# Optimization experiments

Measured on AMD Instinct MI355X. Metric: run time of the kernel, lower is better.

The kernel has to match this reference:

```python
import math
import jax, jax.numpy as jnp
from jax import lax
import numpy as np

D_MODEL = 2048
BATCH = 32
SEQ = 256
DEPTH = 4
DEC_BATCH = 8
DEC_SEQ = 2048
PAST_LEN = 256

GRID_W = 64
BLOCK = 128
EPS = 1e-6
NEG_INF = -1e30
RET_HEADS = 4
RET_DK = 128
RET_DV = 128
RET_WIDTH = RET_HEADS * RET_DV
LRU_WIDTH = 512
LRU_BLOCKS = 4
LRU_BLOCK_DIM = LRU_WIDTH // LRU_BLOCKS
CONV_W = 4
CONV_LEFT = 2
LRU_C = 8.0
ATT_Q_HEADS = 4
ATT_KV_HEADS = 2
ATT_GROUP = ATT_Q_HEADS // ATT_KV_HEADS
HEAD_DIM = 128
WINDOW = 128
ROPE_BASE = 10000.0
SSM_WIDTH = 512
SSM_GROUP = 16
SSM_GROUPS = SSM_WIDTH // SSM_GROUP
SSM_STATE = 64
N_BRANCH = 4
BRANCH_WIDTH = 512
D_FF = 4 * D_MODEL
IN_SIZES = (RET_WIDTH, RET_WIDTH, RET_WIDTH, RET_WIDTH, LRU_WIDTH, LRU_WIDTH,
            ATT_Q_HEADS * HEAD_DIM, ATT_KV_HEADS * HEAD_DIM, ATT_KV_HEADS * HEAD_DIM,
            SSM_WIDTH, N_BRANCH * D_MODEL)
IN_TOTAL = 4 * RET_WIDTH + 2 * LRU_WIDTH + (ATT_Q_HEADS + 2 * ATT_KV_HEADS) * HEAD_DIM + SSM_WIDTH + N_BRANCH * D_MODEL


def rms_norm(x, g):
    xf = x.astype(jnp.float32)
    y = xf * lax.rsqrt(jnp.mean(xf * xf, axis=-1, keepdims=True) + EPS)
    return (y * g.astype(jnp.float32)).astype(x.dtype)


def linear_scan(a, b, h0):
    b = b.at[:, 0].add(a[:, 0] * h0)
    def comb(l, r):
        return (l[0] * r[0], r[0] * l[1] + r[1])
    _, h = lax.associative_scan(comb, (a, b), axis=1)
    return h


def retention_scan(q, k, v, log_gamma, s0):
    B_, L = q.shape[:2]
    n = L // BLOCK
    qc = q.reshape(B_, n, BLOCK, RET_HEADS, RET_DK)
    kc = k.reshape(B_, n, BLOCK, RET_HEADS, RET_DK)
    vc = v.reshape(B_, n, BLOCK, RET_HEADS, RET_DV)
    idx = jnp.arange(BLOCK, dtype=jnp.float32)
    rel = idx[:, None] - idx[None, :]
    decay = jnp.where(rel >= 0, jnp.exp(jnp.maximum(rel, 0.0)[None] * log_gamma[:, None, None]), 0.0)
    scores = jnp.einsum('bnihd,bnjhd->bnhij', qc, kc) * decay
    intra = jnp.einsum('bnhij,bnjhe->bnihe', scores, vc)
    w_end = jnp.exp((BLOCK - 1 - idx)[:, None] * log_gamma[None, :])
    kv = jnp.einsum('bnjhd,bnjhe->bnhde', kc * w_end[..., None], vc)
    chunk_decay = jnp.exp(BLOCK * log_gamma)[:, None, None]
    def step(s, kv_n):
        return chunk_decay * s + kv_n, s
    s_last, s_in = lax.scan(step, s0, jnp.moveaxis(kv, 1, 0))
    w_in = jnp.exp((idx + 1)[:, None] * log_gamma[None, :])
    cross = jnp.einsum('bnihd,bnhde->bnihe', qc * w_in[..., None], jnp.moveaxis(s_in, 0, 1))
    return (intra + cross).reshape(B_, L, RET_HEADS, RET_DV), s_last


def retention(q, k, v, g, decay_logit, gn_gain, s0):
    B_, L, _ = q.shape
    f32 = jnp.float32
    q = q.astype(f32).reshape(B_, L, RET_HEADS, RET_DK) * RET_DK ** -0.5
    k = k.astype(f32).reshape(B_, L, RET_HEADS, RET_DK)
    v = v.astype(f32).reshape(B_, L, RET_HEADS, RET_DV)
    log_gamma = -jax.nn.softplus(-decay_logit.astype(f32))
    o_f, s_f = retention_scan(q, k, v, log_gamma[0], s0[:, 0])
    o_b, s_b = retention_scan(jnp.flip(q, 1), jnp.flip(k, 1), jnp.flip(v, 1), log_gamma[1], s0[:, 1])
    o = o_f + jnp.flip(o_b, 1)
    mu = jnp.mean(o, axis=-1, keepdims=True)
    var = jnp.mean(jnp.square(o - mu), axis=-1, keepdims=True)
    o = ((o - mu) * lax.rsqrt(var + EPS)).reshape(B_, L, RET_WIDTH) * gn_gain.astype(f32)
    return jax.nn.silu(g.astype(f32)) * o, jnp.stack([s_f, s_b], axis=1)


def centred_conv(x, w, b):
    L = x.shape[1]
    xp = jnp.pad(x, ((0, 0), (CONV_LEFT, CONV_W - 1 - CONV_LEFT), (0, 0)))
    return sum(xp[:, j:j + L] * w[j] for j in range(CONV_W)) + b


def rglru_scan(x, w_a, b_a, w_x, b_x, lam, h0):
    B_, L, _ = x.shape
    xb = x.reshape(B_, L, LRU_BLOCKS, LRU_BLOCK_DIM)
    r = jax.nn.sigmoid(jnp.einsum('blnd,nde->blne', xb, w_a).reshape(B_, L, LRU_WIDTH) + b_a)
    i = jax.nn.sigmoid(jnp.einsum('blnd,nde->blne', xb, w_x).reshape(B_, L, LRU_WIDTH) + b_x)
    log_a = -LRU_C * r * jax.nn.softplus(-lam.astype(jnp.float32))
    a = jnp.exp(log_a)
    b = jnp.sqrt(-jnp.expm1(2.0 * log_a)) * (i * x)
    return linear_scan(a, b, h0)


def rglru_mixer(x, gate, p, s0):
    xc = centred_conv(x, p['lru_conv_w'], p['lru_conv_b']).astype(jnp.float32)
    outs, finals = [], []
    for d in range(2):
        xd = xc if d == 0 else jnp.flip(xc, 1)
        h = rglru_scan(xd, p['lru_wa'][d], p['lru_ba'][d], p['lru_wx'][d], p['lru_bx'][d], p['lru_lambda'][d], s0[:, d])
        finals.append(h[:, -1])
        outs.append(h if d == 0 else jnp.flip(h, 1))
    y = jax.nn.gelu(gate.astype(jnp.float32)) * (outs[0] + outs[1])
    return y, jnp.stack(finals, axis=1)


def axial_rope(x):
    L = x.shape[1]
    t = jnp.arange(L)
    row = (t // GRID_W).astype(jnp.float32)
    col = (t % GRID_W).astype(jnp.float32)
    n_pairs = HEAD_DIM // 4
    freqs = ROPE_BASE ** (-jnp.arange(n_pairs, dtype=jnp.float32) / n_pairs)
    ang = jnp.concatenate([row[:, None] * freqs, col[:, None] * freqs], axis=-1)
    cos = jnp.cos(ang)[None, :, None, :].astype(x.dtype)
    sin = jnp.sin(ang)[None, :, None, :].astype(x.dtype)
    x1, x2 = x[..., :HEAD_DIM // 2], x[..., HEAD_DIM // 2:]
    return jnp.concatenate([x1 * cos - x2 * sin, x2 * cos + x1 * sin], axis=-1)


def sink_attend(q, k, v, sink, mask):
    s = jnp.einsum('bqkgd,bskd->bkgqs', q, k).astype(jnp.float32) * HEAD_DIM ** -0.5
    if mask is not None:
        s = jnp.where(mask, s, NEG_INF)
    snk = sink.astype(jnp.float32)[None, :, :, None, None]
    m = jnp.maximum(jnp.max(s, axis=-1, keepdims=True), snk)
    pr = jnp.exp(s - m)
    denom = jnp.sum(pr, axis=-1, keepdims=True) + jnp.exp(snk - m)
    return jnp.einsum('bkgqs,bskd->bqkgd', (pr / denom).astype(v.dtype), v)


def context_attention(q, k, v, sink):
    B_, L = q.shape[:2]
    n = L // BLOCK
    qb = jnp.moveaxis(q.reshape(B_, n, BLOCK, ATT_KV_HEADS, ATT_GROUP, HEAD_DIM), 1, 0)
    snk = sink.reshape(ATT_KV_HEADS, ATT_GROUP)
    out = lax.map(lambda qi: sink_attend(qi, k, v, snk, None), qb)
    return jnp.moveaxis(out, 0, 1).reshape(B_, L, ATT_Q_HEADS * HEAD_DIM)


def latent_attention(q, k, v, ck, cv, sink):
    B_, L = q.shape[:2]
    n = L // BLOCK
    P = ck.shape[1]
    qg = q.reshape(B_, L, ATT_KV_HEADS, ATT_GROUP, HEAD_DIM)
    pad = ((0, 0), (BLOCK, BLOCK), (0, 0), (0, 0))
    kp, vp = jnp.pad(k, pad), jnp.pad(v, pad)
    snk = sink.reshape(ATT_KV_HEADS, ATT_GROUP)
    off = jnp.arange(BLOCK)[:, None] - jnp.arange(3 * BLOCK)[None, :] + BLOCK
    ctx_mask = jnp.ones((BLOCK, P), dtype=bool)
    def blk(i):
        start = i * BLOCK
        qi = lax.dynamic_slice_in_dim(qg, start, BLOCK, axis=1)
        ki = lax.dynamic_slice_in_dim(kp, start, 3 * BLOCK, axis=1)
        vi = lax.dynamic_slice_in_dim(vp, start, 3 * BLOCK, axis=1)
        kpos = start - BLOCK + jnp.arange(3 * BLOCK)
        band = (jnp.abs(off) <= WINDOW) & ((kpos >= 0) & (kpos < L))[None, :]
        mask = jnp.concatenate([band, ctx_mask], axis=1)
        return sink_attend(qi, jnp.concatenate([ki, ck], axis=1), jnp.concatenate([vi, cv], axis=1), snk, mask)
    out = lax.map(blk, jnp.arange(n))
    return jnp.moveaxis(out, 0, 1).reshape(B_, L, ATT_Q_HEADS * HEAD_DIM)


def s5_scan(u, a_re, a_im, log_dt, b_re, b_im, c_re, c_im, h0):
    f32 = jnp.float32
    B_, L, _ = u.shape
    lam = lax.complex(a_re.astype(f32), a_im.astype(f32))
    dt = jnp.exp(log_dt.astype(f32))[:, None]
    a_bar = jnp.exp(lam * dt)
    b_bar = ((a_bar - 1.0) / lam)[..., None] * lax.complex(b_re.astype(f32), b_im.astype(f32))
    ug = u.reshape(B_, L, SSM_GROUPS, SSM_GROUP).astype(jnp.complex64)
    bu = jnp.einsum('blgc,gpc->blgp', ug, b_bar)
    a_seq = jnp.broadcast_to(a_bar, (1, L, SSM_GROUPS, SSM_STATE))
    h = linear_scan(a_seq, bu, h0)
    y = jnp.einsum('blgp,gcp->blgc', h, lax.complex(c_re.astype(f32), c_im.astype(f32))).real
    return y.reshape(B_, L, SSM_WIDTH), h[:, -1]


def s5_mixer(u, p, s0):
    f32 = jnp.float32
    uf = u.astype(f32)
    outs, finals = [], []
    for d in range(2):
        ud = uf if d == 0 else jnp.flip(uf, 1)
        y, hl = s5_scan(ud, p['ssm_a_re'][d], p['ssm_a_im'][d], p['ssm_log_dt'][d], p['ssm_b_re'][d],
                        p['ssm_b_im'][d], p['ssm_c_re'][d], p['ssm_c_im'][d], s0[:, d])
        finals.append(hl)
        outs.append(y if d == 0 else jnp.flip(y, 1))
    y = jax.nn.gelu(outs[0] + outs[1] + p['ssm_d'].astype(f32) * uf)
    out = y * jax.nn.sigmoid(y @ p['ssm_w_glu'].astype(f32) + p['ssm_b_glu'].astype(f32))
    return out, jnp.stack(finals, axis=1)


def token_mixers(h, p, ctx_cache):
    f32 = jnp.float32
    B_, L, _ = h.shape
    is_ctx = ctx_cache is None
    offs = [int(o) for o in np.cumsum(IN_SIZES)[:-1]]
    rq, rk, rv, rg, lx, lgate, aq, ak, av, su, gates = jnp.split(h @ p['w_in'], offs, axis=-1)
    if is_ctx:
        s_ret0 = jnp.zeros((B_, 2, RET_HEADS, RET_DK, RET_DV), f32)
# ... rest of the reference not shown
```

## Files before the change

### kernel.hip

```cpp
#include <hip/hip_runtime.h>
#include <cstdio>
#include <cstdint>

#define LAS __attribute__((address_space(3)))
typedef unsigned short bf16_t;
typedef short bf16x8 __attribute__((ext_vector_type(8)));
typedef short s16x4 __attribute__((ext_vector_type(4)));
typedef float f32x4 __attribute__((ext_vector_type(4)));
typedef float f32x2 __attribute__((ext_vector_type(2)));
typedef unsigned u32x4 __attribute__((ext_vector_type(4)));
typedef unsigned u32x2 __attribute__((ext_vector_type(2)));

namespace pg8 {
constexpr int BM = 256, BK = 64, HALF = 128, HTB = HALF * BK * 2, STAGE_BYTES = 8 * HTB, NXCD = 8, WGM = 8;
__host__ __device__ __forceinline__ int lds_byte(int r, int c) { const int st = (r >> 4) * 2 + (c >> 5), rr = r & 15, cc = c & 31, ob = rr * 64 + cc * 2; return st * 1024 + (ob ^ (((ob >> 9) & 1) << 5)); }
__host__ __device__ __forceinline__ void stage_rc(int b, int& R, int& C) { const int st = b / 1024, sb = b % 1024, swz = sb ^ (((sb >> 9) & 1) << 5); R = (st >> 1) * 16 + swz / 64; C = (st & 1) * 32 + (swz % 64) / 2; }
__host__ __device__ __forceinline__ int perm32(int rho) { const int n = rho >> 4, i = rho & 15; return 8 * (i >> 2) + 4 * n + (i & 3); }
struct Unit { int pm, pn; };
struct Gemm { const bf16_t* A; const bf16_t* Bt; int M, N, K, lda, ldb, a_grp, a_gstride; };
struct StaticOrder {
    int nM, nN, nwg, G, c;
    __host__ __device__ void init(int M, int N, int G_, int c_) { nM = M / BM; nN = N / BM; nwg = nM * nN; G = G_; c = c_; }
    __host__ __device__ bool next(int i, Unit& u) const {
        const long L = (long)i * G + c; if (L >= nwg) return false;
// ... 240 lines not shown
#pragma unroll
        for (int ai = 0; ai < 2; ++ai)
#pragma unroll
            for (int m = 0; m < 4; ++m) { bf16_t* rowp = O + (size_t)(row0 + ai * 128 + m * 16) * ldc + col0;
#pragma unroll
                for (int bj = 0; bj < 2; ++bj) { f32x4 v0 = acc[ai][bj][m][0], v1 = acc[ai][bj][m][1];
                    if (relu2) {
#pragma unroll
                        for (int j = 0; j < 4; ++j) { const float a = fmaxf(v0[j], 0.f), b = fmaxf(v1[j], 0.f); v0[j] = a * a; v1[j] = b * b; } }
                    u32x4 w; w.x = pk2(v0[0], v0[1]); w.y = pk2(v0[2], v0[3]); w.z = pk2(v1[0], v1[1]); w.w = pk2(v1[2], v1[3]);
                    *(u32x4*)(rowp + bj * 128) = w; } }
    }
};
struct EpiResid {
    static constexpr bool PERM = false;
    float* X; const float* gmod;
    __device__ __forceinline__ void operator()(const f32x4 (&acc)[2][2][4][2], const pg8::Unit& u, int wr, int wc, int fr, int fq) const {
        const int row0 = u.pm * 256 + wr * 64 + fr, col0 = u.pn * 256 + wc * 32 + 4 * fq;
        const float* gp = gmod + (size_t)mod_row(u.pm) * 12288 + col0;
        f32x4 gv[2][2];
#pragma unroll
        for (int bj = 0; bj < 2; ++bj)
#pragma unroll
            for (int n = 0; n < 2; ++n) gv[bj][n] = *(const f32x4*)(gp + bj * 128 + n * 16);
#pragma unroll
        for (int ai = 0; ai < 2; ++ai)
#pragma unroll
            for (int m = 0; m < 4; ++m) { float* rowp = X + (size_t)(row0 + ai * 128 + m * 16) * D + col0;
#pragma unroll
                for (int bj = 0; bj < 2; ++bj)
#pragma unroll
                    for (int n = 0; n < 2; ++n) { f32x4* p = (f32x4*)(rowp + bj * 128 + n * 16); *p = *p + gv[bj][n] * acc[ai][bj][m][n]; } }
    }
};
struct EpiGate {
    static constexpr bool PERM = false;
    const bf16_t* P; bf16_t* MG;
    __device__ __forceinline__ void operator()(const f32x4 (&acc)[2][2][4][2], const pg8::Unit& u, int wr, int wc, int fr, int fq) const {
        const int row0 = u.pm * 256 + wr * 64 + fr, ch0 = u.pn * 64 + wc * 16 + 4 * fq;
#pragma unroll
        for (int ai = 0; ai < 2; ++ai)
#pragma unroll
            for (int m = 0; m < 4; ++m) { const size_t row = (size_t)(row0 + ai * 128 + m * 16);
                f32x4 s = (f32x4){0.f, 0.f, 0.f, 0.f};
#pragma unroll
                for (int b = 0; b < 4; ++b) { const u32x2 pw = *(const u32x2*)(P + row * 8192 + b * 2048 + ch0); const f32x4 a = acc[ai][b >> 1][m][b & 1];
                    s[0] += sigmoidf_(a[0]) * bflo(pw.x); s[1] += sigmoidf_(a[1]) * bfhi(pw.x); s[2] += sigmoidf_(a[2]) * bflo(pw.y); s[3] += sigmoidf_(a[3]) * bfhi(pw.y); }
// ... 41 lines not shown
#pragma unroll
                    for (int e = 0; e < 8; ++e) o[e] = yv[e] * sigmoidf_(acc[ai][bj][m][e >> 2][e & 3] + bg[col + e]);
                    u32x4 w; w.x = pk2(o[0], o[1]); w.y = pk2(o[2], o[3]); w.z = pk2(o[4], o[5]); w.w = pk2(o[6], o[7]);
                    *(u32x4*)(O + row * D + 1536 + col) = w; } }
    }
};

template <int MODE> __device__ __forceinline__ int src_col(int n_out, int coloff) {
    if (MODE == 0) return coloff + n_out;
    const int pn = n_out >> 8, c = n_out & 255, b = 2 * (c >> 7) + ((c >> 4) & 1), chl = 16 * ((c >> 5) & 3) + (c & 15);
    return coloff + b * 2048 + pn * 64 + chl;
}
template <int MODE> __device__ __forceinline__ void tr_item(const float* W, int ldsrc, int coloff, int K, bf16_t* WT, int row_off, int nblk, LAS float* scr, int item, int lane) {
    const int kb = item / nblk, nb = item % nblk, k0 = 64 * kb, n0 = 32 * nb;
    const int col = src_col<MODE>(n0 + (lane & 31), coloff);
#pragma unroll 8
    for (int i = 0; i < 32; ++i) { const int kk = 2 * i + (lane >> 5); scr[kk * 33 + (lane & 31)] = W[(size_t)(k0 + kk) * ldsrc + col]; }
    asm volatile("s_waitcnt lgkmcnt(0)" ::: "memory");
    const int c = lane & 7;
#pragma unroll
    for (int j = 0; j < 4; ++j) { const int n = (lane >> 3) + 8 * j; const LAS float* s = scr + (8 * c) * 33 + n;
        u32x4 o; o.x = pk2(s[0 * 33], s[1 * 33]); o.y = pk2(s[2 * 33], s[3 * 33]); o.z = pk2(s[4 * 33], s[5 * 33]); o.w = pk2(s[6 * 33], s[7 * 33]);
        *(u32x4*)(WT + (size_t)(row_off + n0 + n) * K + k0 + 8 * c) = o; }
    asm volatile("s_waitcnt lgkmcnt(0)" ::: "memory");
}
__device__ __forceinline__ void prologue_weights(tab_t in, unsigned char* ws, LAS unsigned char* lds, int gw, int NGW, int wave, int lane) {
    LAS float* scr = (LAS float*)(lds + wave * 16384);
    constexpr int I1 = 32 * 144, I2 = 32 * 256, I3 = 8 * 64, I4 = 32 * 64, I5 = 32 * 256, I6 = 128 * 64, I7 = 8 * 16;
    constexpr int PER = I1 + I2 + 4 * I3 + I4 + I5 + I6 + I7;
    for (int it = gw; it < DEPTH * PER; it += NGW) {
        const int l = it / PER; int r = it % PER;
// ... 17 lines not shown
        *(u32x4*)(WL + ((size_t)l * 2048 + rr) * 512 + kc * 8) = o;
    }
}
__device__ __forceinline__ void prologue_mod(tab_t in, unsigned char* ws, LAS unsigned char* lds, int bid, int G, int tid, int wave, int lane) {
    LAS float* sc = (LAS float*)lds;
    LAS float* red = (LAS float*)(lds + 73728);
    for (int i = tid; i < 9 * 2048; i += 512) { const int r = i >> 11, k = i & 2047; const float v = r == 0 ? in[I_CCTX][k] : in[I_C][(r - 1) * 2048 + k]; sc[i] = siluf_(v); }
    __syncthreads();
    float* MOD = (float*)(ws + WS_MOD);
    for (int it = bid; it < DEPTH * 192; it += G) {
        const int l = it / 192, cb = it % 192, col = cb * 64 + lane, kbase = wave * 256;
        const float* w = in[I_WMOD] + ((size_t)l * 2048 + kbase) * 12288 + col;
        float acc[9];
#pragma unroll
        for (int r = 0; r < 9; ++r) acc[r] = 0.f;
        for (int k = 0; k < 256; k += 4) {
            const float w0 = w[(size_t)k * 12288], w1 = w[(size_t)(k + 1) * 12288], w2 = w[(size_t)(k + 2) * 12288], w3 = w[(size_t)(k + 3) * 12288];
#pragma unroll
            for (int r = 0; r < 9; ++r) { const f32x4 s4 = *(const LAS f32x4*)(sc + r * 2048 + kbase + k); acc[r] += s4[0] * w0 + s4[1] * w1 + s4[2] * w2 + s4[3] * w3; }
        }
#pragma unroll
        for (int r = 0; r < 9; ++r) red[(wave * 9 + r) * 64 + lane] = acc[r];
        __syncthreads();
        for (int i = tid; i < 576; i += 512) { const int r = i >> 6, cl = i & 63; float s = in[I_BMOD][l * 12288 + cb * 64 + cl];
#pragma unroll
            for (int w8 = 0; w8 < 8; ++w8) s += red[(w8 * 9 + r) * 64 + cl];
            MOD[(size_t)(l * 9 + r) * 12288 + cb * 64 + cl] = s; }
        __syncthreads();
    }
}
// ... 228 lines not shown
            oacc[mt] = mfma16(frag_tr(Vs, 288, 4 * G4, 16 + 4 * G4, 16 * mt, lane), pf0, oacc[mt]);
            oacc[mt] = mfma16(frag_tr(Vs, 288, 32 + 4 * G4, 48 + 4 * G4, 16 * mt, lane), pf1, oacc[mt]); }
    }
    lsum += __shfl_xor(lsum, 16); lsum += __shfl_xor(lsum, 32);
    const float inv = 1.0f / lsum;
    bf16_t* op = O + (rbase + qb * 64 + qq) * D + 1024 + head * 128 + 4 * G4;
#pragma unroll
    for (int mt = 0; mt < 8; ++mt) { u32x2 w; w.x = pk2(oacc[mt][0] * inv, oacc[mt][1] * inv); w.y = pk2(oacc[mt][2] * inv, oacc[mt][3] * inv); *(u32x2*)(op + 16 * mt) = w; }
}
__device__ __forceinline__ void m2_ssm_scan(const float* BU, bf16_t* HS, const float* A16l, const float* sre, const float* sim, float* out, int l, int item, int tid) {
    const int seq = item >> 3, g = (item & 7) * 4 + (tid >> 7), c = tid & 127, dir = c >> 6, p = c & 63;
    const bool lat = seq >= 32; const int chunk0 = lat ? 512 + (seq - 32) * 128 : seq * 16, N = lat ? 128 : 16;
    const float ar = A16l[((dir * 32 + g) * 64 + p) * 2], ai = A16l[((dir * 32 + g) * 64 + p) * 2 + 1];
    float hr = 0.f, hi = 0.f;
    if (lat) { const size_t ix = ((size_t)(((seq - 32) * 4 + l) * 2 + dir) * 32 + g) * 64 + p; hr = sre[ix]; hi = sim[ix]; }
    for (int st = 0; st < N; ++st) { const int chunk = chunk0 + (dir == 0 ? st : N - 1 - st);
        bf16_t* hp = HS + ((size_t)chunk * 32 + g) * 256 + dir * 128 + p; hp[0] = (bf16_t)(pk2(hr, 0.f) & 0xffffu); hp[64] = (bf16_t)(pk2(hi, 0.f) & 0xffffu);
        const float* bp = BU + ((size_t)g * NCHUNK16 + chunk) * 256 + dir * 128 + p; const float br = bp[0], bi = bp[64];
        const float nr = ar * hr - ai * hi + br, ni = ar * hi + ai * hr + bi; hr = nr; hi = ni; }
    if (!lat) { const size_t ix = ((size_t)((seq * 4 + l) * 2 + dir) * 32 + g) * 64 + p; out[O_NSRE + ix] = hr; out[O_NSIM + ix] = hi; }
}
__device__ __forceinline__ void m2_ret_scan(const float* KV, bf16_t* SIN, const float* sret, const float* decl, float* out, int l, int gtid, int NT) {
    for (int idx = gtid; idx < 40 * 4 * 2 * 128 * 32; idx += NT) {
        const int dk4 = (idx & 31) * 4, dv = (idx >> 5) & 127, dir = (idx >> 12) & 1, hh = (idx >> 13) & 3, seq = idx >> 15;
        const bool lat = seq >= 32; const int c0 = lat ? 64 + (seq - 32) * 16 : seq * 2, N = lat ? 16 : 2;
        const float g128 = __builtin_amdgcn_exp2f(128.0f * ret_log2gamma(decl[dir * 4 + hh]));
        f32x4 S = (f32x4){0.f, 0.f, 0.f, 0.f};
        if (lat) { const float* sp = sret + ((size_t)((((seq - 32) * 4 + l) * 2 + dir) * 4 + hh) * 128 + dk4) * 128 + dv; S = (f32x4){sp[0], sp[128], sp[256], sp[384]}; }
        for (int st = 0; st < N; ++st) { const int cn = c0 + (dir == 0 ? st : N - 1 - st); const size_t off = (size_t)((cn * 4 + hh) * 2 + dir) * 16384 + (size_t)dv * 128 + dk4;
            u32x2 w; w.x = pk2(S[0], S[1]); w.y = pk2(S[2], S[3]); *(u32x2*)(SIN + off) = w;
            S = S * g128 + *(const f32x4*)(KV + off); }
        if (!lat) { float* op = out + O_NRET + ((size_t)(((seq * 4 + l) * 2 + dir) * 4 + hh) * 128 + dk4) * 128 + dv; op[0] = S[0]; op[128] = S[1]; op[256] = S[2]; op[384] = S[3]; }
    }
}

__device__ __forceinline__ void m3_lru_scan(const bf16_t* LA, const bf16_t* LB, float* HF, const bf16_t* PROJ, bf16_t* O, const float* slru, float* out, LAS unsigned char* lds, int l, int task, int wave, int lane) {
    const bool lat = task >= 256; const int seq = lat ? 32 + ((task - 256) >> 3) : task >> 3, cg = task & 7;
    const size_t rbase = lat ? (size_t)MCTX + (size_t)(seq - 32) * 2048 : (size_t)seq * 256; const int T = lat ? 256 : 32;
    const int ch = cg * 64 + lane, seg = wave;
    LAS float* sA = (LAS float*)lds;
    LAS float* sH = sA + 1024;
    float As = 0.f, hf = 0.f, Ab = 0.f, hb = 0.f;
    { const bf16_t* pa = LA + (rbase + (size_t)seg * T) * 1024 + ch; const bf16_t* pb = LB + (rbase + (size_t)seg * T) * 1024 + ch;
#pragma unroll 8
      for (int t = 0; t < T; ++t) { const float la = bf2f(pa[(size_t)t * 1024]), lb = bf2f(pb[(size_t)t * 1024]); hf = __builtin_amdgcn_exp2f(la) * hf + lb; As += la; }
#pragma unroll 8
      for (int t = T - 1; t >= 0; --t) { const float la = bf2f(pa[(size_t)t * 1024 + 512]), lb = bf2f(pb[(size_t)t * 1024 + 512]); hb = __builtin_amdgcn_exp2f(la) * hb + lb; Ab += la; } }
    __syncthreads();
    sA[seg * 64 + lane] = As; sH[seg * 64 + lane] = hf; sA[512 + seg * 64 + lane] = Ab; sH[512 + seg * 64 + lane] = hb;
    __syncthreads();
    float hinf = 0.f, hinb = 0.f;
    if (lat) { hinf = slru[(size_t)(((seq - 32) * 4 + l) * 2 + 0) * 512 + ch]; hinb = slru[(size_t)(((seq - 32) * 4 + l) * 2 + 1) * 512 + ch]; }
    for (int s = 0; s < seg; ++s) hinf = __builtin_amdgcn_exp2f(sA[s * 64 + lane]) * hinf + sH[s * 64 + lane];
    for (int s = 7; s > seg; --s) hinb = __builtin_amdgcn_exp2f(sA[512 + s * 64 + lane]) * hinb + sH[512 + s * 64 + lane];
    { const bf16_t* pa = LA + (rbase + (size_t)seg * T) * 1024 + ch; const bf16_t* pb = LB + (rbase + (size_t)seg * T) * 1024 + ch; float* ph = HF + (rbase + (size_t)seg * T) * 512 + ch;
      float h = hinf;
#pragma unroll 8
      for (int t = 0; t < T; ++t) { const float la = bf2f(pa[(size_t)t * 1024]), lb = bf2f(pb[(size_t)t * 1024]); h = __builtin_amdgcn_exp2f(la) * h + lb; ph[(size_t)t * 512] = h; }
      if (!lat && seg == 7) out[O_NLRU + (size_t)((seq * 4 + l) * 2 + 0) * 512 + ch] = h;
      asm volatile("s_waitcnt vmcnt(0)" ::: "memory");
      __syncthreads();
      h = hinb;
      const bf16_t* pg = PROJ + (rbase + (size_t)seg * T) * NPROJ + C_LG + ch; bf16_t* po = O + (rbase + (size_t)seg * T) * D + 512 + ch;
#pragma unroll 8
      for (int t = T - 1; t >= 0; --t) { const float la = bf2f(pa[(size_t)t * 1024 + 512]), lb = bf2f(pb[(size_t)t * 1024 + 512]); h = __builtin_amdgcn_exp2f(la) * h + lb;
          const float y = gelu_tanh(bf2f(pg[(size_t)t * NPROJ])) * (ph[(size_t)t * 512] + h); po[(size_t)t * D] = (bf16_t)(pk2(y, 0.f) & 0xffffu); }
      if (!lat && seg == 0) out[O_NLRU + (size_t)((seq * 4 + l) * 2 + 1) * 512 + ch] = h; }
}
__device__ __forceinline__ void m3_ssm_y(const bf16_t* PROJ, const bf16_t* KMl, const bf16_t* CMl, const bf16_t* HS, bf16_t* YS, int unit, int wave, int lane) {
    const int g = unit >> 3, bt0 = (unit & 7) * 12, fr = lane & 15, G4 = lane >> 4;
    const bf16_t* KMg = KMl + (size_t)g * 65536; const bf16_t* CMg = CMl + (size_t)g * 65536;
    bf16x8 kf[2][8], cf[2][8];
#pragma unroll
    for (int qi = 0; qi < 2; ++qi)
#pragma unroll
        for (int ks = 0; ks < 8; ++ks) { kf[qi][ks] = *(const bf16x8*)(KMg + (size_t)((2 * wave + qi) * 16 + fr) * 256 + ks * 32 + G4 * 8); cf[qi][ks] = *(const bf16x8*)(CMg + (size_t)((2 * wave + qi) * 16 + fr) * 256 + ks * 32 + G4 * 8); }
    for (int bt = bt0; bt < bt0 + 12; ++bt) {
        const int chunk = bt * 16 + fr;
        const bf16_t* up = PROJ + (size_t)(chunk * 16 + (G4 >> 1)) * NPROJ + C_SU + 16 * g + 8 * (G4 & 1);
        const bf16_t* hp = HS + ((size_t)chunk * 32 + g) * 256 + G4 * 8;
        f32x4 acc[2] = {(f32x4){0.f, 0.f, 0.f, 0.f}, (f32x4){0.f, 0.f, 0.f, 0.f}};
#pragma unroll
// ... 44 lines not shown
        o[mt] = oi + of * wfi + ob * wbi; sum += (o[mt][0] + o[mt][1]) + (o[mt][2] + o[mt][3]);
    }
    sum += __shfl_xor(sum, 16); sum += __shfl_xor(sum, 32);
    const float mu = sum * (1.0f / 128.0f); float q = 0.f;
#pragma unroll
    for (int mt = 0; mt < 8; ++mt) { o[mt] = o[mt] - mu; q += (o[mt][0] * o[mt][0] + o[mt][1] * o[mt][1]) + (o[mt][2] * o[mt][2] + o[mt][3] * o[mt][3]); }
    q += __shfl_xor(q, 16); q += __shfl_xor(q, 32);
    const float rstd = rsqrtf(q * (1.0f / 128.0f) + EPS);
#pragma unroll
    for (int mt = 0; mt < 8; ++mt) { const int dv0 = 16 * mt + 4 * G4; const f32x4 gn4 = *(const f32x4*)(gnl + hh * 128 + dv0);
        const u32x2 gw = *(const u32x2*)(PROJ + (row0 + i) * NPROJ + C_RG + hh * 128 + dv0);
        const float g0 = siluf_(bflo(gw.x)), g1 = siluf_(bfhi(gw.x)), g2 = siluf_(bflo(gw.y)), g3 = siluf_(bfhi(gw.y));
        u32x2 w; w.x = pk2(o[mt][0] * rstd * gn4[0] * g0, o[mt][1] * rstd * gn4[1] * g1); w.y = pk2(o[mt][2] * rstd * gn4[2] * g2, o[mt][3] * rstd * gn4[3] * g3);
        *(u32x2*)(O + (row0 + i) * D + hh * 128 + dv0) = w; }
}
#ifndef PH_PRO
#define PH_PRO 1
#endif
#ifndef PH_NORM1
#define PH_NORM1 1
#endif
#ifndef PH_GIN
#define PH_GIN 1
#endif
#ifndef PH_M1
#define PH_M1 1
#endif
#ifndef PH_M2
#define PH_M2 1
#endif
// ... 27 lines not shown
    int lane, wave, gtid, gw;
#define REIDX() do { tid = threadIdx.x; asm volatile("" : "+v"(tid)); lane = tid & 63; wave = __builtin_amdgcn_readfirstlane(tid >> 6); gtid = bid * 512 + tid; gw = bid * 8 + wave; } while (0)
    REIDX();
    unsigned char* ws = (unsigned char*)in_tab()[N_IN + 1]; float* out = (float*)in_tab()[N_IN];
    if (tid < 4) ((LAS unsigned*)(lds + LDS_MISC))[tid] = 0u;
    __syncthreads();
    XcdBarrier bar = xcd_barrier_post((unsigned*)(ws + WS_CTL) + CW_BAR, (volatile LAS unsigned*)(lds + LDS_MISC));
#define GRID_BAR() do { XcdBarrier b2_ = bar; asm volatile("" : "+s"(b2_.x)); xcd_barrier(b2_); } while (0)
    float* MOD = (float*)(ws + WS_MOD);
    bf16_t* H = (bf16_t*)(ws + WS_H); bf16_t* PROJ = (bf16_t*)(ws + WS_PROJ); bf16_t* OB = (bf16_t*)(ws + WS_O); bf16_t* PB = (bf16_t*)(ws + WS_P); bf16_t* MG = (bf16_t*)(ws + WS_MG);
    bf16_t* XC = (bf16_t*)(ws + WS_XC); bf16_t* LA = (bf16_t*)(ws + WS_LA); bf16_t* LB = (bf16_t*)(ws + WS_LB); float* HF = (float*)(ws + WS_HF); bf16_t* YS = (bf16_t*)(ws + WS_YS);
    float* BU = (float*)(ws + WS_BU); bf16_t* HS = (bf16_t*)(ws + WS_HS); float* KV = (float*)(ws + WS_KV); bf16_t* SIN = (bf16_t*)(ws + WS_SIN);
    float* X = out;

#if PH_PRO
        REIDX();
    prologue_weights(in_tab(), ws, lds, gw, NGW, wave, lane);
    prologue_lru_w(in_tab(), ws, gtid, NT);
    __syncthreads();
    prologue_mod(in_tab(), ws, lds, bid, G, tid, wave, lane);
    prologue_ssm(in_tab(), ws, lds, (bid + 128) % G, G, tid);
#endif
    GRID_BAR();

    for (int l = 0; l < DEPTH; ++l) {
        const float* modl = MOD + (size_t)l * 9 * 12288;
#if PH_NORM1
        REIDX();
        norm_phase(INP(I_XP), INP(I_XS), X, l == 0, INP(I_NORM1) + l * D, modl, 0, 1, H, gw, NGW, lane);
#endif
        GRID_BAR();
#if PH_GIN
        REIDX();
        { pg8::Gemm g{H, (const bf16_t*)(ws + WS_WIN1) + (size_t)l * NPROJ * D, MTOK, NPROJ, D, D, D, 1 << 20, 0}; pg8::StaticOrder S; S.init(MTOK, NPROJ, G, bid);
          EpiStore E{PROJ, NPROJ, 0}; pg8::gemm_phase<EpiStore>(lds, g, S, E); }
#endif
        GRID_BAR();
#if PH_M1
        REIDX();
        m1_attn_prep(PROJ, INP(I_QN) + l * 128, INP(I_KN) + l * 128, out, l, gtid, NT);
        m1_lru_conv(PROJ, XC, INP(I_LCW) + l * 4 * 512, INP(I_LCB) + l * 512, gtid, NT);
        for (int u = bid; u < 256; u += G) m1_ssm_bu(PROJ, (const bf16_t*)(ws + WS_SSMB) + (size_t)l * 32 * 65536, BU, u, wave, lane);
        for (int u = bid; u < NCHUNK128 * 4; u += G) m1_ret_kv(PROJ, KV, INP(I_RDEC) + l * 8, lds, u, tid, wave, lane);
#endif
        GRID_BAR();
#if PH_M2
        REIDX();
        { pg8::Gemm g{XC, (const bf16_t*)(ws + WS_WLRU) + (size_t)l * 2048 * 512, MTOK, 2048, 512, 512, 512, 1 << 20, 0}; pg8::StaticOrder S; S.init(MTOK, 2048, G, bid);
          EpiLru E{XC, LA, LB, INP(I_LBA) + l * 1024, INP(I_LBX) + l * 1024, INP(I_LLAM) + l * 1024}; pg8::gemm_phase<EpiLru>(lds, g, S, E); }
        for (int u = bid; u < 768; u += G) m2_attn_unit(PROJ, INP(I_CK), INP(I_CV), OB, INP(I_SINK) + l * 4, lds, u, l, tid, wave, lane);
        for (int it = bid; it < 320; it += G) m2_ssm_scan(BU, HS, (const float*)(ws + WS_A16) + (size_t)l * 2 * 32 * 64 * 2, INP(I_SSRE), INP(I_SSIM), out, l, it, tid);
        m2_ret_scan(KV, SIN, INP(I_SRET), INP(I_RDEC) + l * 8, out, l, gtid, NT);
#endif
        GRID_BAR();
#if PH_M3
        REIDX();
        for (int t = bid; t < 320; t += G) m3_lru_scan(LA, LB, HF, PROJ, OB, INP(I_SLRU), out, lds, l, t, wave, lane);
        for (int u = bid; u < 256; u += G) m3_ssm_y(PROJ, (const bf16_t*)(ws + WS_SSMK) + (size_t)l * 32 * 65536, (const bf16_t*)(ws + WS_SSMC) + (size_t)l * 32 * 65536, HS, YS, u, wave, lane);
        for (int u = bid; u < NCHUNK128 * 4; u += G) m3_ret_out(PROJ, SIN, OB, INP(I_RDEC) + l * 8, INP(I_RGN) + l * 512, lds, u, tid, wave, lane);
#endif
        GRID_BAR();
#if PH_M4
        REIDX();
        { pg8::Gemm g{YS, (const bf16_t*)(ws + WS_WGLU) + (size_t)l * 512 * 512, MTOK, 512, 512, 512, 512, 1 << 20, 0}; pg8::StaticOrder S; S.init(MTOK, 512, G, bid);
          EpiGlu E{YS, OB, INP(I_SBGLU) + l * 512}; pg8::gemm_phase<EpiGlu>(lds, g, S, E); }
#endif
        GRID_BAR();
#if PH_GP
        REIDX();
        { pg8::Gemm g{OB, (const bf16_t*)(ws + WS_WBR) + (size_t)l * 8192 * 512, MTOK, 8192, 512, D, 512, 8, 512}; pg8::StaticOrder S; S.init(MTOK, 8192, G, bid);
          EpiStore E{PB, 8192, 0}; pg8::gemm_phase<EpiStore>(lds, g, S, E); }
#endif
        GRID_BAR();
#if PH_GG
        REIDX();
        { pg8::Gemm g{H, (const bf16_t*)(ws + WS_WGATE) + (size_t)l * 8192 * D, MTOK, 8192, D, D, D, 1 << 20, 0}; pg8::StaticOrder S; S.init(MTOK, 8192, G, bid);
          EpiGate E{PB, MG}; pg8::gemm_phase<EpiGate>(lds, g, S, E); }
#endif
        GRID_BAR();
#if PH_GO
        REIDX();
        { pg8::Gemm g{MG, (const bf16_t*)(ws + WS_WOUT) + (size_t)l * D * D, MTOK, D, D, D, D, 1 << 20, 0}; pg8::StaticOrder S; S.init(MTOK, D, G, bid);
          EpiResid E{X, modl + 2 * 2048}; pg8::gemm_phase<EpiResid>(lds, g, S, E); }
#endif
        GRID_BAR();
#if PH_NORM2
        REIDX();
        norm_phase(nullptr, nullptr, X, false, INP(I_NORM2) + l * D, modl, 3, 4, H, gw, NGW, lane);
#endif
        GRID_BAR();
#if PH_FFN
        REIDX();
        { pg8::Gemm g{H, (const bf16_t*)(ws + WS_WFF1) + (size_t)l * DFF * D, MTOK, DFF, D, D, D, 1 << 20, 0}; pg8::StaticOrder S; S.init(MTOK, DFF, G, bid);
          EpiStore E{PB, DFF, 1}; pg8::gemm_phase<EpiStore>(lds, g, S, E); }
        GRID_BAR();
        { pg8::Gemm g{PB, (const bf16_t*)(ws + WS_WFF2) + (size_t)l * D * DFF, MTOK, D, DFF, DFF, DFF, 1 << 20, 0}; pg8::StaticOrder S; S.init(MTOK, D, G, bid);
          EpiResid E{X, modl + 5 * 2048}; pg8::gemm_phase<EpiResid>(lds, g, S, E); }
        GRID_BAR();
#endif
    }
}

extern "C" void kernel_launch(void* const* d_in, const int* in_sizes, int n_in, void* d_out, int out_size, void* d_ws, size_t ws_size, hipStream_t stream) {
    static int grid = 0;
    if (grid == 0) {
        if (n_in != N_IN || (size_t)out_size != O_END || ws_size < WS_END) { fprintf(stderr, "kernel_launch: unexpected shapes (n_in %d, out %d, ws %zu; need ws >= %zu)\n", n_in, out_size, ws_size, (size_t)WS_END); grid = -1; return; }
        int dev = 0, cus = 0;
        if (hipGetDevice(&dev) != hipSuccess || hipDeviceGetAttribute(&cus, hipDeviceAttributeMultiprocessorCount, dev) != hipSuccess) { grid = -1; return; }
        if (hipFuncSetAttribute((const void*)fwd_kernel, hipFuncAttributeMaxDynamicSharedMemorySize, LDS_BYTES) != hipSuccess) { fprintf(stderr, "kernel_launch: hipFuncSetAttribute failed\n"); grid = -1; return; }
        int per_cu = 0;
        if (hipOccupancyMaxActiveBlocksPerMultiprocessor(&per_cu, (const void*)fwd_kernel, 512, LDS_BYTES) != hipSuccess || per_cu < 1) { fprintf(stderr, "kernel_launch: occupancy query says %d blocks per CU\n", per_cu); grid = -1; (void)hipGetLastError(); return; }
        grid = cus;
// ... 9 lines not shown
```

Baseline: 17.76 ms.

## Restructure LRU, SSM and retention scans for more parallelism and batched loads

New measurement: 15.21 ms. 14.3% less time.

```diff
diff --git a/kernel.hip b/kernel.hip
--- a/kernel.hip
+++ b/kernel.hip
@@ -278,7 +278,7 @@
 };
 struct EpiResid {
     static constexpr bool PERM = false;
-    float* X; const float* gmod;
+    const float* X; float* Xo; const float* gmod;
     __device__ __forceinline__ void operator()(const f32x4 (&acc)[2][2][4][2], const pg8::Unit& u, int wr, int wc, int fr, int fq) const {
         const int row0 = u.pm * 256 + wr * 64 + fr, col0 = u.pn * 256 + wc * 32 + 4 * fq;
         const float* gp = gmod + (size_t)mod_row(u.pm) * 12288 + col0;
@@ -290,11 +290,11 @@
 #pragma unroll
         for (int ai = 0; ai < 2; ++ai)
 #pragma unroll
-            for (int m = 0; m < 4; ++m) { float* rowp = X + (size_t)(row0 + ai * 128 + m * 16) * D + col0;
+            for (int m = 0; m < 4; ++m) { const size_t ro = (size_t)(row0 + ai * 128 + m * 16) * D + col0;
 #pragma unroll
                 for (int bj = 0; bj < 2; ++bj)
 #pragma unroll
-                    for (int n = 0; n < 2; ++n) { f32x4* p = (f32x4*)(rowp + bj * 128 + n * 16); *p = *p + gv[bj][n] * acc[ai][bj][m][n]; } }
+                    for (int n = 0; n < 2; ++n) { const size_t o = ro + bj * 128 + n * 16; *(f32x4*)(Xo + o) = *(const f32x4*)(X + o) + gv[bj][n] * acc[ai][bj][m][n]; } }
     }
 };
 struct EpiGate {
@@ -366,7 +366,7 @@
 template <int MODE> __device__ __forceinline__ void tr_item(const float* W, int ldsrc, int coloff, int K, bf16_t* WT, int row_off, int nblk, LAS float* scr, int item, int lane) {
     const int kb = item / nblk, nb = item % nblk, k0 = 64 * kb, n0 = 32 * nb;
     const int col = src_col<MODE>(n0 + (lane & 31), coloff);
-#pragma unroll 8
+#pragma unroll
     for (int i = 0; i < 32; ++i) { const int kk = 2 * i + (lane >> 5); scr[kk * 33 + (lane & 31)] = W[(size_t)(k0 + kk) * ldsrc + col]; }
     asm volatile("s_waitcnt lgkmcnt(0)" ::: "memory");
     const int c = lane & 7;
@@ -414,6 +414,7 @@
         float acc[9];
 #pragma unroll
         for (int r = 0; r < 9; ++r) acc[r] = 0.f;
+#pragma unroll 4
         for (int k = 0; k < 256; k += 4) {
             const float w0 = w[(size_t)k * 12288], w1 = w[(size_t)(k + 1) * 12288], w2 = w[(size_t)(k + 2) * 12288], w3 = w[(size_t)(k + 3) * 12288];
 #pragma unroll
@@ -672,58 +673,90 @@
     const float ar = A16l[((dir * 32 + g) * 64 + p) * 2], ai = A16l[((dir * 32 + g) * 64 + p) * 2 + 1];
     float hr = 0.f, hi = 0.f;
     if (lat) { const size_t ix = ((size_t)(((seq - 32) * 4 + l) * 2 + dir) * 32 + g) * 64 + p; hr = sre[ix]; hi = sim[ix]; }
-    for (int st = 0; st < N; ++st) { const int chunk = chunk0 + (dir == 0 ? st : N - 1 - st);
-        bf16_t* hp = HS + ((size_t)chunk * 32 + g) * 256 + dir * 128 + p; hp[0] = (bf16_t)(pk2(hr, 0.f) & 0xffffu); hp[64] = (bf16_t)(pk2(hi, 0.f) & 0xffffu);
-        const float* bp = BU + ((size_t)g * NCHUNK16 + chunk) * 256 + dir * 128 + p; const float br = bp[0], bi = bp[64];
-        const float nr = ar * hr - ai * hi + br, ni = ar * hi + ai * hr + bi; hr = nr; hi = ni; }
+    const long step = dir == 0 ? 1 : -1; const int cfirst = chunk0 + (dir == 0 ? 0 : N - 1);
+    const float* bp = BU + ((size_t)g * NCHUNK16 + cfirst) * 256 + dir * 128 + p;
+    bf16_t* hp = HS + ((size_t)cfirst * 32 + g) * 256 + dir * 128 + p;
+    for (int s0 = 0; s0 < N; s0 += 16) {
+        float br[16], bi[16];
+#pragma unroll
+        for (int k = 0; k < 16; ++k) { br[k] = bp[(long)(s0 + k) * step * 256]; bi[k] = bp[(long)(s0 + k) * step * 256 + 64]; }
+#pragma unroll
+        for (int k = 0; k < 16; ++k) { bf16_t* h2 = hp + (long)(s0 + k) * step * 8192; h2[0] = (bf16_t)(pk2(hr, 0.f) & 0xffffu); h2[64] = (bf16_t)(pk2(hi, 0.f) & 0xffffu);
+            const float nr = ar * hr - ai * hi + br[k], ni = ar * hi + ai * hr + bi[k]; hr = nr; hi = ni; }
+    }
     if (!lat) { const size_t ix = ((size_t)((seq * 4 + l) * 2 + dir) * 32 + g) * 64 + p; out[O_NSRE + ix] = hr; out[O_NSIM + ix] = hi; }
+}
+template <int N> __device__ __forceinline__ f32x4 ret_scan_run(const float* KV, bf16_t* SIN, f32x4 S, float g128, int c0, int dir, size_t inner) {
+    f32x4 kv[N];
+#pragma unroll
+    for (int st = 0; st < N; ++st) { const int cn = c0 + (dir == 0 ? st : N - 1 - st); kv[st] = *(const f32x4*)(KV + (size_t)cn * 131072 + inner); }
+#pragma unroll
+    for (int st = 0; st < N; ++st) { const int cn = c0 + (dir == 0 ? st : N - 1 - st); u32x2 w; w.x = pk2(S[0], S[1]); w.y = pk2(S[2], S[3]); *(u32x2*)(SIN + (size_t)cn * 131072 + inner) = w; S = S * g128 + kv[st]; }
+    return S;
 }
 __device__ __forceinline__ void m2_ret_scan(const float* KV, bf16_t* SIN, const float* sret, const float* decl, float* out, int l, int gtid, int NT) {
     for (int idx = gtid; idx < 40 * 4 * 2 * 128 * 32; idx += NT) {
         const int dk4 = (idx & 31) * 4, dv = (idx >> 5) & 127, dir = (idx >> 12) & 1, hh = (idx >> 13) & 3, seq = idx >> 15;
-        const bool lat = seq >= 32; const int c0 = lat ? 64 + (seq - 32) * 16 : seq * 2, N = lat ? 16 : 2;
+        const bool lat = seq >= 32; const int c0 = lat ? 64 + (seq - 32) * 16 : seq * 2;
         const float g128 = __builtin_amdgcn_exp2f(128.0f * ret_log2gamma(decl[dir * 4 + hh]));
+        const size_t inner = (size_t)(hh * 2 + dir) * 16384 + (size_t)dv * 128 + dk4;
         f32x4 S = (f32x4){0.f, 0.f, 0.f, 0.f};
-        if (lat) { const float* sp = sret + ((size_t)((((seq - 32) * 4 + l) * 2 + dir) * 4 + hh) * 128 + dk4) * 128 + dv; S = (f32x4){sp[0], sp[128], sp[256], sp[384]}; }
-        for (int st = 0; st < N; ++st) { const int cn = c0 + (dir == 0 ? st : N - 1 - st); const size_t off = (size_t)((cn * 4 + hh) * 2 + dir) * 16384 + (size_t)dv * 128 + dk4;
-            u32x2 w; w.x = pk2(S[0], S[1]); w.y = pk2(S[2], S[3]); *(u32x2*)(SIN + off) = w;
-            S = S * g128 + *(const f32x4*)(KV + off); }
-        if (!lat) { float* op = out + O_NRET + ((size_t)(((seq * 4 + l) * 2 + dir) * 4 + hh) * 128 + dk4) * 128 + dv; op[0] = S[0]; op[128] = S[1]; op[256] = S[2]; op[384] = S[3]; }
-    }
-}
-
-__device__ __forceinline__ void m3_lru_scan(const bf16_t* LA, const bf16_t* LB, float* HF, const bf16_t* PROJ, bf16_t* O, const float* slru, float* out, LAS unsigned char* lds, int l, int task, int wave, int lane) {
-    const bool lat = task >= 256; const int seq = lat ? 32 + ((task - 256) >> 3) : task >> 3, cg = task & 7;
-    const size_t rbase = lat ? (size_t)MCTX + (size_t)(seq - 32) * 2048 : (size_t)seq * 256; const int T = lat ? 256 : 32;
-    const int ch = cg * 64 + lane, seg = wave;
+        if (lat) { const float* sp = sret + ((size_t)((((seq - 32) * 4 + l) * 2 + dir) * 4 + hh) * 128 + dk4) * 128 + dv; S = (f32x4){sp[0], sp[128], sp[256], sp[384]};
+            S = ret_scan_run<16>(KV, SIN, S, g128, c0, dir, inner); }
+        else { S = ret_scan_run<2>(KV, SIN, S, g128, c0, dir, inner);
+            float* op = out + O_NRET + ((size_t)(((seq * 4 + l) * 2 + dir) * 4 + hh) * 128 + dk4) * 128 + dv; op[0] = S[0]; op[128] = S[1]; op[256] = S[2]; op[384] = S[3]; }
+    }
+}
+
+template <int T> __device__ __forceinline__ void lru_task(const bf16_t* LA, const bf16_t* LB, const bf16_t* PROJ, bf16_t* O, const float* slru, float* out, LAS unsigned char* lds, int l, bool lat, int seq, int cg, size_t rbase, int tid, int wave, int lane) {
+    constexpr int TB = T < 16 ? T : 16;
+    const int chl = lane & 15, seg = wave * 4 + (lane >> 4), ch = cg * 16 + chl;
     LAS float* sA = (LAS float*)lds;
     LAS float* sH = sA + 1024;
+    LAS float* hl = (LAS float*)(lds + 8192) + tid;
+    const bf16_t* pa = LA + (rbase + (size_t)seg * T) * 1024 + ch; const bf16_t* pb = LB + (rbase + (size_t)seg * T) * 1024 + ch;
     float As = 0.f, hf = 0.f, Ab = 0.f, hb = 0.f;
-    { const bf16_t* pa = LA + (rbase + (size_t)seg * T) * 1024 + ch; const bf16_t* pb = LB + (rbase + (size_t)seg * T) * 1024 + ch;
-#pragma unroll 8
-      for (int t = 0; t < T; ++t) { const float la = bf2f(pa[(size_t)t * 1024]), lb = bf2f(pb[(size_t)t * 1024]); hf = __builtin_amdgcn_exp2f(la) * hf + lb; As += la; }
-#pragma unroll 8
-      for (int t = T - 1; t >= 0; --t) { const float la = bf2f(pa[(size_t)t * 1024 + 512]), lb = bf2f(pb[(size_t)t * 1024 + 512]); hb = __builtin_amdgcn_exp2f(la) * hb + lb; Ab += la; } }
-    __syncthreads();
-    sA[seg * 64 + lane] = As; sH[seg * 64 + lane] = hf; sA[512 + seg * 64 + lane] = Ab; sH[512 + seg * 64 + lane] = hb;
+#pragma unroll 1
+    for (int t0 = 0; t0 < T; t0 += TB) { unsigned short ra[TB], rb[TB]; const bf16_t* qa = pa + (size_t)t0 * 1024; const bf16_t* qb = pb + (size_t)t0 * 1024;
+#pragma unroll
+        for (int k = 0; k < TB; ++k) { ra[k] = qa[k * 1024]; rb[k] = qb[k * 1024]; }
+#pragma unroll
+        for (int k = 0; k < TB; ++k) { const float la = bf2f(ra[k]); hf = __builtin_amdgcn_exp2f(la) * hf + bf2f(rb[k]); As += la; } }
+#pragma unroll 1
+    for (int t0 = T - TB; t0 >= 0; t0 -= TB) { unsigned short ra[TB], rb[TB]; const bf16_t* qa = pa + (size_t)t0 * 1024 + 512; const bf16_t* qb = pb + (size_t)t0 * 1024 + 512;
+#pragma unroll
+        for (int k = 0; k < TB; ++k) { ra[k] = qa[k * 1024]; rb[k] = qb[k * 1024]; }
+#pragma unroll
+        for (int k = TB - 1; k >= 0; --k) { const float la = bf2f(ra[k]); hb = __builtin_amdgcn_exp2f(la) * hb + bf2f(rb[k]); Ab += la; } }
+    __syncthreads();
+    sA[seg * 16 + chl] = As; sH[seg * 16 + chl] = hf; sA[512 + seg * 16 + chl] = Ab; sH[512 + seg * 16 + chl] = hb;
     __syncthreads();
     float hinf = 0.f, hinb = 0.f;
     if (lat) { hinf = slru[(size_t)(((seq - 32) * 4 + l) * 2 + 0) * 512 + ch]; hinb = slru[(size_t)(((seq - 32) * 4 + l) * 2 + 1) * 512 + ch]; }
-    for (int s = 0; s < seg; ++s) hinf = __builtin_amdgcn_exp2f(sA[s * 64 + lane]) * hinf + sH[s * 64 + lane];
-    for (int s = 7; s > seg; --s) hinb = __builtin_amdgcn_exp2f(sA[512 + s * 64 + lane]) * hinb + sH[512 + s * 64 + lane];
-    { const bf16_t* pa = LA + (rbase + (size_t)seg * T) * 1024 + ch; const bf16_t* pb = LB + (rbase + (size_t)seg * T) * 1024 + ch; float* ph = HF + (rbase + (size_t)seg * T) * 512 + ch;
-      float h = hinf;
-#pragma unroll 8
-      for (int t = 0; t < T; ++t) { const float la = bf2f(pa[(size_t)t * 1024]), lb = bf2f(pb[(size_t)t * 1024]); h = __builtin_amdgcn_exp2f(la) * h + lb; ph[(size_t)t * 512] = h; }
-      if (!lat && seg == 7) out[O_NLRU + (size_t)((seq * 4 + l) * 2 + 0) * 512 + ch] = h;
-      asm volatile("s_waitcnt vmcnt(0)" ::: "memory");
-      __syncthreads();
-      h = hinb;
-      const bf16_t* pg = PROJ + (rbase + (size_t)seg * T) * NPROJ + C_LG + ch; bf16_t* po = O + (rbase + (size_t)seg * T) * D + 512 + ch;
-#pragma unroll 8
-      for (int t = T - 1; t >= 0; --t) { const float la = bf2f(pa[(size_t)t * 1024 + 512]), lb = bf2f(pb[(size_t)t * 1024 + 512]); h = __builtin_amdgcn_exp2f(la) * h + lb;
-          const float y = gelu_tanh(bf2f(pg[(size_t)t * NPROJ])) * (ph[(size_t)t * 512] + h); po[(size_t)t * D] = (bf16_t)(pk2(y, 0.f) & 0xffffu); }
-      if (!lat && seg == 0) out[O_NLRU + (size_t)((seq * 4 + l) * 2 + 1) * 512 + ch] = h; }
+    for (int s = 0; s < seg; ++s) hinf = __builtin_amdgcn_exp2f(sA[s * 16 + chl]) * hinf + sH[s * 16 + chl];
+    for (int s = 31; s > seg; --s) hinb = __builtin_amdgcn_exp2f(sA[512 + s * 16 + chl]) * hinb + sH[512 + s * 16 + chl];
+    float h = hinf;
+#pragma unroll 1
+    for (int t0 = 0; t0 < T; t0 += TB) { unsigned short ra[TB], rb[TB]; const bf16_t* qa = pa + (size_t)t0 * 1024; const bf16_t* qb = pb + (size_t)t0 * 1024;
+#pragma unroll
+        for (int k = 0; k < TB; ++k) { ra[k] = qa[k * 1024]; rb[k] = qb[k * 1024]; }
+#pragma unroll
+        for (int k = 0; k < TB; ++k) { h = __builtin_amdgcn_exp2f(bf2f(ra[k])) * h + bf2f(rb[k]); hl[(t0 + k) * 512] = h; } }
+    if (!lat && seg == 31) out[O_NLRU + (size_t)((seq * 4 + l) * 2 + 0) * 512 + ch] = h;
+    h = hinb;
+    const bf16_t* pg = PROJ + (rbase + (size_t)seg * T) * NPROJ + C_LG + ch; bf16_t* po = O + (rbase + (size_t)seg * T) * D + 512 + ch;
+#pragma unroll 1
+    for (int t0 = T - TB; t0 >= 0; t0 -= TB) { unsigned short ra[TB], rb[TB], rg[TB]; const bf16_t* qa = pa + (size_t)t0 * 1024 + 512; const bf16_t* qb = pb + (size_t)t0 * 1024 + 512; const bf16_t* qg = pg + (size_t)t0 * NPROJ; bf16_t* qo = po + (size_t)t0 * D;
+#pragma unroll
+        for (int k = 0; k < TB; ++k) { ra[k] = qa[k * 1024]; rb[k] = qb[k * 1024]; rg[k] = qg[k * NPROJ]; }
+#pragma unroll
+        for (int k = TB - 1; k >= 0; --k) { h = __builtin_amdgcn_exp2f(bf2f(ra[k])) * h + bf2f(rb[k]);
+            const float y = gelu_tanh(bf2f(rg[k])) * (hl[(t0 + k) * 512] + h); qo[k * D] = (bf16_t)(pk2(y, 0.f) & 0xffffu); } }
+    if (!lat && seg == 0) out[O_NLRU + (size_t)((seq * 4 + l) * 2 + 1) * 512 + ch] = h;
+}
+__device__ __forceinline__ void m3_lru_scan(const bf16_t* LA, const bf16_t* LB, const bf16_t* PROJ, bf16_t* O, const float* slru, float* out, LAS unsigned char* lds, int l, int task, int tid, int wave, int lane) {
+    if (task < 256) { const int seq = 32 + (task >> 5); lru_task<64>(LA, LB, PROJ, O, slru, out, lds, l, true, seq, task & 31, (size_t)MCTX + (size_t)(seq - 32) * 2048, tid, wave, lane); }
+    else { const int t2 = task - 256, seq = t2 >> 5; lru_task<8>(LA, LB, PROJ, O, slru, out, lds, l, false, seq, t2 & 31, (size_t)seq * 256, tid, wave, lane); }
 }
 __device__ __forceinline__ void m3_ssm_y(const bf16_t* PROJ, const bf16_t* KMl, const bf16_t* CMl, const bf16_t* HS, bf16_t* YS, int unit, int wave, int lane) {
     const int g = unit >> 3, bt0 = (unit & 7) * 12, fr = lane & 15, G4 = lane >> 4;
@@ -798,6 +831,45 @@
         u32x2 w; w.x = pk2(o[mt][0] * rstd * gn4[0] * g0, o[mt][1] * rstd * gn4[1] * g1); w.y = pk2(o[mt][2] * rstd * gn4[2] * g2, o[mt][3] * rstd * gn4[3] * g3);
         *(u32x2*)(O + (row0 + i) * D + hh * 128 + dv0) = w; }
 }
+#ifndef REP_PRO
+#define REP_PRO 1
+#endif
+#ifndef REP_NORM1
+#define REP_NORM1 1
+#endif
+#ifndef REP_GIN
+#define REP_GIN 1
+#endif
+#ifndef REP_M1
+#define REP_M1 1
+#endif
+#ifndef REP_M2
+#define REP_M2 1
+#endif
+#ifndef REP_M3
+#define REP_M3 1
+#endif
+#ifndef REP_M4
+#define REP_M4 1
+#endif
+#ifndef REP_GP
+#define REP_GP 1
+#endif
+#ifndef REP_GG
+#define REP_GG 1
+#endif
+#ifndef REP_GO
+#define REP_GO 1
+#endif
+#ifndef REP_NORM2
+#define REP_NORM2 1
+#endif
+#ifndef REP_FF1
+#define REP_FF1 1
+#endif
+#ifndef REP_FF2
+#define REP_FF2 1
+#endif
 #ifndef PH_PRO
 #define PH_PRO 1
 #endif
@@ -855,88 +927,116 @@
     float* X = out;
 
 #if PH_PRO
-        REIDX();
+    for (int rep = 0; rep < REP_PRO; ++rep) {
+    REIDX();
     prologue_weights(in_tab(), ws, lds, gw, NGW, wave, lane);
     prologue_lru_w(in_tab(), ws, gtid, NT);
     __syncthreads();
     prologue_mod(in_tab(), ws, lds, bid, G, tid, wave, lane);
     prologue_ssm(in_tab(), ws, lds, (bid + 128) % G, G, tid);
+    }
 #endif
     GRID_BAR();
 
     for (int l = 0; l < DEPTH; ++l) {
         const float* modl = MOD + (size_t)l * 9 * 12288;
 #if PH_NORM1
+        for (int rep = 0; rep < REP_NORM1; ++rep) {
         REIDX();
         norm_phase(INP(I_XP), INP(I_XS), X, l == 0, INP(I_NORM1) + l * D, modl, 0, 1, H, gw, NGW, lane);
+        }
 #endif
         GRID_BAR();
 #if PH_GIN
+        for (int rep = 0; rep < REP_GIN; ++rep) {
         REIDX();
         { pg8::Gemm g{H, (const bf16_t*)(ws + WS_WIN1) + (size_t)l * NPROJ * D, MTOK, NPROJ, D, D, D, 1 << 20, 0}; pg8::StaticOrder S; S.init(MTOK, NPROJ, G, bid);
           EpiStore E{PROJ, NPROJ, 0}; pg8::gemm_phase<EpiStore>(lds, g, S, E); }
+        }
 #endif
         GRID_BAR();
 #if PH_M1
         REIDX();
         m1_attn_prep(PROJ, INP(I_QN) + l * 128, INP(I_KN) + l * 128, out, l, gtid, NT);
+        for (int rep = 0; rep < REP_M1; ++rep) {
+        REIDX();
         m1_lru_conv(PROJ, XC, INP(I_LCW) + l * 4 * 512, INP(I_LCB) + l * 512, gtid, NT);
         for (int u = bid; u < 256; u += G) m1_ssm_bu(PROJ, (const bf16_t*)(ws + WS_SSMB) + (size_t)l * 32 * 65536, BU, u, wave, lane);
         for (int u = bid; u < NCHUNK128 * 4; u += G) m1_ret_kv(PROJ, KV, INP(I_RDEC) + l * 8, lds, u, tid, wave, lane);
+        }
 #endif
         GRID_BAR();
 #if PH_M2
+        for (int rep = 0; rep < REP_M2; ++rep) {
         REIDX();
         { pg8::Gemm g{XC, (const bf16_t*)(ws + WS_WLRU) + (size_t)l * 2048 * 512, MTOK, 2048, 512, 512, 512, 1 << 20, 0}; pg8::StaticOrder S; S.init(MTOK, 2048, G, bid);
           EpiLru E{XC, LA, LB, INP(I_LBA) + l * 1024, INP(I_LBX) + l * 1024, INP(I_LLAM) + l * 1024}; pg8::gemm_phase<EpiLru>(lds, g, S, E); }
         for (int u = bid; u < 768; u += G) m2_attn_unit(PROJ, INP(I_CK), INP(I_CV), OB, INP(I_SINK) + l * 4, lds, u, l, tid, wave, lane);
         for (int it = bid; it < 320; it += G) m2_ssm_scan(BU, HS, (const float*)(ws + WS_A16) + (size_t)l * 2 * 32 * 64 * 2, INP(I_SSRE), INP(I_SSIM), out, l, it, tid);
         m2_ret_scan(KV, SIN, INP(I_SRET), INP(I_RDEC) + l * 8, out, l, gtid, NT);
+        }
 #endif
         GRID_BAR();
 #if PH_M3
-        REIDX();
-        for (int t = bid; t < 320; t += G) m3_lru_scan(LA, LB, HF, PROJ, OB, INP(I_SLRU), out, lds, l, t, wave, lane);
+        for (int rep = 0; rep < REP_M3; ++rep) {
+        REIDX();
+        for (int t = bid; t < 1280; t += G) m3_lru_scan(LA, LB, PROJ, OB, INP(I_SLRU), out, lds, l, t, tid, wave, lane);
         for (int u = bid; u < 256; u += G) m3_ssm_y(PROJ, (const bf16_t*)(ws + WS_SSMK) + (size_t)l * 32 * 65536, (const bf16_t*)(ws + WS_SSMC) + (size_t)l * 32 * 65536, HS, YS, u, wave, lane);
         for (int u = bid; u < NCHUNK128 * 4; u += G) m3_ret_out(PROJ, SIN, OB, INP(I_RDEC) + l * 8, INP(I_RGN) + l * 512, lds, u, tid, wave, lane);
+        }
 #endif
         GRID_BAR();
 #if PH_M4
+        for (int rep = 0; rep < REP_M4; ++rep) {
         REIDX();
         { pg8::Gemm g{YS, (const bf16_t*)(ws + WS_WGLU) + (size_t)l * 512 * 512, MTOK, 512, 512, 512, 512, 1 << 20, 0}; pg8::StaticOrder S; S.init(MTOK, 512, G, bid);
           EpiGlu E{YS, OB, INP(I_SBGLU) + l * 512}; pg8::gemm_phase<EpiGlu>(lds, g, S, E); }
+        }
 #endif
         GRID_BAR();
 #if PH_GP
+        for (int rep = 0; rep < REP_GP; ++rep) {
         REIDX();
         { pg8::Gemm g{OB, (const bf16_t*)(ws + WS_WBR) + (size_t)l * 8192 * 512, MTOK, 8192, 512, D, 512, 8, 512}; pg8::StaticOrder S; S.init(MTOK, 8192, G, bid);
           EpiStore E{PB, 8192, 0}; pg8::gemm_phase<EpiStore>(lds, g, S, E); }
+        }
 #endif
         GRID_BAR();
 #if PH_GG
+        for (int rep = 0; rep < REP_GG; ++rep) {
         REIDX();
         { pg8::Gemm g{H, (const bf16_t*)(ws + WS_WGATE) + (size_t)l * 8192 * D, MTOK, 8192, D, D, D, 1 << 20, 0}; pg8::StaticOrder S; S.init(MTOK, 8192, G, bid);
           EpiGate E{PB, MG}; pg8::gemm_phase<EpiGate>(lds, g, S, E); }
+        }
 #endif
         GRID_BAR();
 #if PH_GO
+        for (int rep = 0; rep < REP_GO; ++rep) {
         REIDX();
         { pg8::Gemm g{MG, (const bf16_t*)(ws + WS_WOUT) + (size_t)l * D * D, MTOK, D, D, D, D, 1 << 20, 0}; pg8::StaticOrder S; S.init(MTOK, D, G, bid);
-          EpiResid E{X, modl + 2 * 2048}; pg8::gemm_phase<EpiResid>(lds, g, S, E); }
+          EpiResid E{X, rep == REP_GO - 1 ? X : (float*)PB, modl + 2 * 2048}; pg8::gemm_phase<EpiResid>(lds, g, S, E); }
+        }
 #endif
         GRID_BAR();
 #if PH_NORM2
+        for (int rep = 0; rep < REP_NORM2; ++rep) {
         REIDX();
         norm_phase(nullptr, nullptr, X, false, INP(I_NORM2) + l * D, modl, 3, 4, H, gw, NGW, lane);
+        }
 #endif
         GRID_BAR();
 #if PH_FFN
+        for (int rep = 0; rep < REP_FF1; ++rep) {
         REIDX();
         { pg8::Gemm g{H, (const bf16_t*)(ws + WS_WFF1) + (size_t)l * DFF * D, MTOK, DFF, D, D, D, 1 << 20, 0}; pg8::StaticOrder S; S.init(MTOK, DFF, G, bid);
           EpiStore E{PB, DFF, 1}; pg8::gemm_phase<EpiStore>(lds, g, S, E); }
-        GRID_BAR();
+        }
+        GRID_BAR();
+        for (int rep = 0; rep < REP_FF2; ++rep) {
+        REIDX();
         { pg8::Gemm g{PB, (const bf16_t*)(ws + WS_WFF2) + (size_t)l * D * DFF, MTOK, D, DFF, DFF, DFF, 1 << 20, 0}; pg8::StaticOrder S; S.init(MTOK, D, G, bid);
-          EpiResid E{X, modl + 5 * 2048}; pg8::gemm_phase<EpiResid>(lds, g, S, E); }
+          EpiResid E{X, rep == REP_FF2 - 1 ? X : (float*)PROJ, modl + 5 * 2048}; pg8::gemm_phase<EpiResid>(lds, g, S, E); }
+        }
         GRID_BAR();
 #endif
     }
```
